# Performance work log

Hardware: AMD Instinct MI355X
Metric: run time of the kernel (lower is better)

## Reference

```python
"""Hybrid chunk-causal streaming-encoder trunk: 4 layers of parallel head groups.

Each layer is one sub-layer with a single mixer:
  x <- x + g(c) * W_out( concat[ FoX(h) * silu(gate_fox), MLA(h) * silu(gate_mla) ] )
  h  = RMSNorm(x) * (1 + scale(c)) + shift(c)
The FoX group holds 8 forgetting-attention heads and the MLA group holds 8
multi-head latent attention heads. One combined input projection feeds both groups
and one output projection merges them. A final RMSNorm closes the trunk.

Inputs:
  x         (BATCH, SEQ, D_MODEL) float32   residual stream
  c         (BATCH, D_MODEL)      float32   per-sequence conditioning vector
  positions (BATCH, SEQ)          int32     absolute frame positions (stream offset + index)
  per-layer parameters stacked on a leading DEPTH axis, plus final_g (D_MODEL,)
Output:
  (BATCH, SEQ, D_MODEL)
"""
import jax, jax.numpy as jnp
from jax import lax
import numpy as np

D_MODEL = 1024
BATCH = 8
SEQ = 4096
DEPTH = 4

CHUNK = 64
Q_BLOCK = 128

D_MIX = D_MODEL
FOX_HEADS = 8
FOX_HEAD_DIM = 64
FOX_W = FOX_HEADS * FOX_HEAD_DIM
MLA_HEADS = 8
MLA_NOPE = 64
MLA_ROPE = 32
MLA_V = 64
MLA_W = MLA_HEADS * MLA_V
Q_LORA = 256
KV_LORA = 128
ROPE_THETA = 10000.0
EPS = 1e-6

IN_SIZES = (FOX_W, FOX_W, FOX_W, FOX_HEADS, FOX_W,
            Q_LORA, KV_LORA, MLA_ROPE, MLA_W)
N_IN = FOX_W * 4 + FOX_HEADS + Q_LORA + KV_LORA + MLA_ROPE + MLA_W


def rms_norm(x, g):
    xf = x.astype(jnp.float32)
    y = xf * lax.rsqrt(jnp.mean(xf * xf, axis=-1, keepdims=True) + EPS) * g.astype(jnp.float32)
    return y.astype(x.dtype)


def to_blocks(a):
    b, s = a.shape[0], a.shape[1]
    return a.reshape((b, s // Q_BLOCK, Q_BLOCK) + a.shape[2:]).swapaxes(0, 1)


def from_blocks(a):
    nb, b, qb = a.shape[0], a.shape[1], a.shape[2]
    return a.swapaxes(0, 1).reshape((b, nb * qb) + a.shape[3:])


def apply_rope(t, cos, sin):
    tf = t.astype(jnp.float32)
    t1, t2 = jnp.split(tf, 2, axis=-1)
    out = jnp.concatenate([t1 * cos - t2 * sin, t2 * cos + t1 * sin], axis=-1)
    return out.astype(t.dtype)


def fox_attention(q, k, v, log_f):
    """Forgetting attention. q,k,v (B,S,H,Dh); log_f (B,S,H) float32.
    logit[t,s] = q_t.k_s / sqrt(Dh) + sum_{s<j<=t} log f_j, for s <= t (per-frame causal)."""
    s_len = q.shape[1]
    cum = jnp.cumsum(log_f, axis=1)
    cum_k = cum.transpose(0, 2, 1)
    key_idx = jnp.arange(s_len)
    scale = FOX_HEAD_DIM ** -0.5

    def block(args):
        qb, cum_qb, start = args
        s = jnp.einsum('bqhd,bkhd->bhqk', qb, k, preferred_element_type=jnp.float32) * scale
        s = s + cum_qb.transpose(0, 2, 1)[..., None] - cum_k[:, :, None, :]
        q_idx = start + jnp.arange(Q_BLOCK)
        mask = key_idx[None, :] <= q_idx[:, None]
        p = jax.nn.softmax(jnp.where(mask, s, -jnp.inf), axis=-1)
        return jnp.einsum('bhqk,bkhd->bqhd', p.astype(v.dtype), v)

    starts = jnp.arange(s_len // Q_BLOCK, dtype=jnp.int32) * Q_BLOCK
    out = lax.map(block, (to_blocks(q), to_blocks(cum), starts))
    return from_blocks(out)


def mla_attention(q_nope, q_rope, k_nope, k_rope, v):
    """Latent attention with decoupled rotary key, block-causal over CHUNK-sized chunks.
    q_nope/k_nope (B,S,H,NOPE); q_rope (B,S,H,ROPE); k_rope (B,S,ROPE) shared; v (B,S,H,V)."""
    s_len = q_nope.shape[1]
    key_chunk = jnp.arange(s_len) // CHUNK
    scale = (MLA_NOPE + MLA_ROPE) ** -0.5

    def block(args):
        qn, qr, start = args
        s = jnp.einsum('bqhd,bkhd->bhqk', qn, k_nope, preferred_element_type=jnp.float32)
        s = s + jnp.einsum('bqhr,bkr->bhqk', qr, k_rope, preferred_element_type=jnp.float32)
        q_chunk = (start + jnp.arange(Q_BLOCK)) // CHUNK
        mask = key_chunk[None, :] <= q_chunk[:, None]
        p = jax.nn.softmax(jnp.where(mask, s * scale, -jnp.inf), axis=-1)
        return jnp.einsum('bhqk,bkhd->bqhd', p.astype(v.dtype), v)

    starts = jnp.arange(s_len // Q_BLOCK, dtype=jnp.int32) * Q_BLOCK
    out = lax.map(block, (to_blocks(q_nope), to_blocks(q_rope), starts))
    return from_blocks(out)


def setup_inputs(seed: int = 0) -> dict:
    key = jax.random.key(seed)
    ks = jax.random.split(key, 16)
    f32 = jnp.float32
    x = jax.random.normal(ks[0], (BATCH, SEQ, D_MODEL), f32)
    c = jax.random.normal(ks[1], (BATCH, D_MODEL), f32)
    offset = jax.random.randint(ks[2], (BATCH,), 0, 16, dtype=jnp.int32) * CHUNK
    positions = (offset[:, None] + jnp.arange(SEQ, dtype=jnp.int32)[None, :]).astype(jnp.int32)
    norm_g = 1.0 + 0.02 * jax.random.normal(ks[3], (DEPTH, D_MODEL), f32)
    w_ada = 0.5 * jax.random.normal(ks[4], (DEPTH, D_MODEL, 3 * D_MODEL), f32) * D_MODEL ** -0.5
    b_ada = 0.02 * jax.random.normal(ks[5], (DEPTH, 3 * D_MODEL), f32)
    w_in = jax.random.normal(ks[6], (DEPTH, D_MODEL, N_IN), f32) * D_MODEL ** -0.5
    b_f = jax.random.uniform(ks[7], (DEPTH, FOX_HEADS), f32, 1.0, 4.0)
    q_norm_g = 1.0 + 0.02 * jax.random.normal(ks[8], (DEPTH, Q_LORA), f32)
    w_uq = jax.random.normal(ks[9], (DEPTH, Q_LORA, MLA_HEADS * (MLA_NOPE + MLA_ROPE)), f32) * Q_LORA ** -0.5
    kv_norm_g = 1.0 + 0.02 * jax.random.normal(ks[10], (DEPTH, KV_LORA), f32)
    w_ukv = jax.random.normal(ks[11], (DEPTH, KV_LORA, MLA_HEADS * (MLA_NOPE + MLA_V)), f32) * KV_LORA ** -0.5
    w_out = jax.random.normal(ks[12], (DEPTH, D_MIX, D_MODEL), f32) * D_MIX ** -0.5
    final_g = 1.0 + 0.02 * jax.random.normal(ks[13], (D_MODEL,), f32)
    return {"x": x, "c": c, "positions": positions, "norm_g": norm_g, "w_ada": w_ada,
            "b_ada": b_ada, "w_in": w_in, "b_f": b_f, "q_norm_g": q_norm_g, "w_uq": w_uq,
            "kv_norm_g": kv_norm_g, "w_ukv": w_ukv, "w_out": w_out, "final_g": final_g}


def reference(x, c, positions, norm_g, w_ada, b_ada, w_in, b_f, q_norm_g, w_uq,
              kv_norm_g, w_ukv, w_out, final_g):
    b, s_len, _ = x.shape
    splits = [int(i) for i in np.cumsum(IN_SIZES)[:-1]]

    inv_freq = 1.0 / (ROPE_THETA ** (jnp.arange(0, MLA_ROPE, 2, dtype=jnp.float32) / MLA_ROPE))
    ang = positions.astype(jnp.float32)[..., None] * inv_freq
    cos, sin = jnp.cos(ang), jnp.sin(ang)

    c_act = jax.nn.silu(c)
    for l in range(DEPTH):
        mod = c_act @ w_ada[l] + b_ada[l]
        shift, scale, gate = jnp.split(mod, 3, axis=-1)
        h = rms_norm(x, norm_g[l]) * (1.0 + scale[:, None, :]) + shift[:, None, :]

        z = h @ w_in[l]
        fq, fk, fv, ff, fg, q_lat, kv_lat, k_r, mg = jnp.split(z, splits, axis=-1)

        log_f = jax.nn.log_sigmoid(ff.astype(jnp.float32) + b_f[l].astype(jnp.float32))
        y_fox = fox_attention(fq.reshape(b, s_len, FOX_HEADS, FOX_HEAD_DIM),
                              fk.reshape(b, s_len, FOX_HEADS, FOX_HEAD_DIM),
                              fv.reshape(b, s_len, FOX_HEADS, FOX_HEAD_DIM), log_f)
        y_fox = y_fox.reshape(b, s_len, FOX_W) * jax.nn.silu(fg)

        q = (rms_norm(q_lat, q_norm_g[l]) @ w_uq[l]).reshape(b, s_len, MLA_HEADS, MLA_NOPE + MLA_ROPE)
        q_nope, q_rope = q[..., :MLA_NOPE], q[..., MLA_NOPE:]
        q_rope = apply_rope(q_rope, cos[:, :, None, :], sin[:, :, None, :])
        kv = (rms_norm(kv_lat, kv_norm_g[l]) @ w_ukv[l]).reshape(b, s_len, MLA_HEADS, MLA_NOPE + MLA_V)
        k_nope, v = kv[..., :MLA_NOPE], kv[..., MLA_NOPE:]
        k_rope = apply_rope(k_r, cos, sin)
        y_mla = mla_attention(q_nope, q_rope, k_nope, k_rope, v)
        y_mla = y_mla.reshape(b, s_len, MLA_W) * jax.nn.silu(mg)

        y = jnp.concatenate([y_fox, y_mla], axis=-1) @ w_out[l]
        x = x + gate[:, None, :] * y

    return rms_norm(x, final_g)
```

## Files before the change

kernel.hip:

```cpp
#include <hip/hip_runtime.h>
#include <hip/hip_cooperative_groups.h>
#include <cstdio>
#include <cstdint>
#include <cmath>
namespace cg = cooperative_groups;
__device__ __forceinline__ int otid(int wave_s) { int l; asm volatile("v_mbcnt_lo_u32_b32 %0, -1, 0\n\tv_mbcnt_hi_u32_b32 %0, -1, %0" : "=v"(l)); int w = wave_s; asm volatile("" : "+s"(w)); return (w << 6) | l; }
namespace pg8 {
#define PG8_LAS __attribute__((address_space(3)))
typedef unsigned short bf16_t;
typedef short bf16x8 __attribute__((ext_vector_type(8)));
typedef float f32x4 __attribute__((ext_vector_type(4)));
typedef unsigned u32x4 __attribute__((ext_vector_type(4)));
constexpr int BM = 256, BK = 64, HALF = 128, HTB = HALF * BK * 2  , STAGE_BYTES = 8 * HTB, NXCD = 8, WGM = 8;

__host__ __device__ __forceinline__ int lds_byte(int r, int c) { const int st = (r >> 4) * 2 + (c >> 5), rr = r & 15, cc = c & 31, ob = rr * 64 + cc * 2; return st * 1024 + (ob ^ (((ob >> 9) & 1) << 5)); }
__host__ __device__ __forceinline__ void stage_rc(int b, int& R, int& C) { const int st = b / 1024, sb = b % 1024, swz = sb ^ (((sb >> 9) & 1) << 5); R = (st >> 1) * 16 + swz / 64; C = (st & 1) * 32 + (swz % 64) / 2; }
__host__ __device__ __forceinline__ int perm32(int rho) { const int n = rho >> 4, i = rho & 15; return 8 * (i >> 2) + 4 * n + (i & 3); }

struct Unit { int pm, pn; };
struct Gemm { const bf16_t* A; const bf16_t* Bt; int M, N, K; };

struct StaticOrder {
    int nM, nN, nwg, G, c;
    __host__ __device__ void init(int M, int N, int G_, int c_) { nM = M / BM; nN = N / BM; nwg = nM * nN; G = G_; c = c_; }
// ... 218 lines not shown
            XB_SPIN(xb_ld(&bar[XB_XGEN(x)]) == gen, bar);
            __builtin_amdgcn_fence(__ATOMIC_ACQUIRE, "agent");
            asm volatile("s_waitcnt vmcnt(0)" ::: "memory");
        }
    }
    __syncthreads();
}

using pg8::Unit;
struct EpiIn {
    static constexpr bool PERM = false, AFTER_DRAIN = false;
    unsigned char* ws; const float* BF;
    __device__ __forceinline__ void operator()(const f32x4 (&acc)[2][2][4][2], const Unit& u, int wr, int wc, int fr, int fq) const {
        const int row0 = u.pm * 256 + wr * 64 + fr;
        bf16_t* QF = (bf16_t*)(ws + WS_QF); bf16_t* GATE = (bf16_t*)(ws + WS_GATE); bf16_t* QLAT = (bf16_t*)(ws + WS_QLAT); bf16_t* KVLAT = (bf16_t*)(ws + WS_KVLAT); bf16_t* KR = (bf16_t*)(ws + WS_KR);
        float* LOGF = (float*)(ws + WS_LOGF); float* SSQQ = (float*)(ws + WS_SSQQ); float* SSQK = (float*)(ws + WS_SSQK); const float* COS = (const float*)(ws + WS_COS); const float* SIN = (const float*)(ws + WS_SIN);
        if (u.pn == 8) {
#pragma unroll
            for (int ai = 0; ai < 2; ++ai)
#pragma unroll
                for (int m = 0; m < 4; ++m) {
                    float s = 0.f;
#pragma unroll
                    for (int bj = 0; bj < 2; ++bj)
#pragma unroll
                        for (int n = 0; n < 2; ++n) { const f32x4 x = acc[ai][bj][m][n]; s += (x[0] * x[0] + x[1] * x[1]) + (x[2] * x[2] + x[3] * x[3]); }
                    s += shx(s, 16, fq * 16 + fr); s += shx(s, 32, fq * 16 + fr);
                    if (fq == 0) SSQQ[(size_t)(row0 + ai * 128 + m * 16) * 4 + wc] = s;
                }
        } else if (u.pn == 9) {
#pragma unroll
            for (int ai = 0; ai < 2; ++ai)
#pragma unroll
                for (int m = 0; m < 4; ++m) {
                    float s = 0.f;
#pragma unroll
                    for (int n = 0; n < 2; ++n) { const f32x4 x = acc[ai][0][m][n]; s += (x[0] * x[0] + x[1] * x[1]) + (x[2] * x[2] + x[3] * x[3]); }
                    s += shx(s, 16, fq * 16 + fr); s += shx(s, 32, fq * 16 + fr);
                    if (fq == 0) SSQK[(size_t)(row0 + ai * 128 + m * 16) * 4 + wc] = s;
                }
        }
#pragma unroll
        for (int bj = 0; bj < 2; ++bj) {
            const int gcol = u.pn * 256 + bj * 128 + wc * 32;
            if (gcol < 1536) {
                const int seg = gcol >> 9; bf16_t* base = QF + (size_t)seg * ((WS_KF - WS_QF) / 2); const float sc = seg == 0 ? C2F : 1.f; const int c0 = (gcol & 511) + 4 * fq;
#pragma unroll
                for (int ai = 0; ai < 2; ++ai)
#pragma unroll
                    for (int m = 0; m < 4; ++m) { bf16_t* rp = base + (size_t)(row0 + ai * 128 + m * 16) * 512 + c0;
#pragma unroll
                        for (int n = 0; n < 2; ++n) *(u32x2*)(rp + 16 * n) = pk4(acc[ai][bj][m][n] * sc); }
            } else if (gcol < 2048 || (gcol >= 2464 && gcol < 2976)) {
                const int c0 = (gcol < 2048 ? gcol - 1536 : gcol - 2464 + 512) + 4 * fq;
#pragma unroll
                for (int ai = 0; ai < 2; ++ai)
#pragma unroll
                    for (int m = 0; m < 4; ++m) { bf16_t* rp = GATE + (size_t)(row0 + ai * 128 + m * 16) * 1024 + c0;
#pragma unroll
                        for (int n = 0; n < 2; ++n) *(u32x2*)(rp + 16 * n) = pk4(silu4(acc[ai][bj][m][n])); }
            } else if (gcol < 2304) {
                const int c0 = gcol - 2048 + 4 * fq;
#pragma unroll
                for (int ai = 0; ai < 2; ++ai)
#pragma unroll
                    for (int m = 0; m < 4; ++m) { bf16_t* rp = QLAT + (size_t)(row0 + ai * 128 + m * 16) * 256 + c0;
#pragma unroll
                        for (int n = 0; n < 2; ++n) *(u32x2*)(rp + 16 * n) = pk4(acc[ai][bj][m][n]); }
            } else if (gcol < 2432) {
                const int c0 = gcol - 2304 + 4 * fq;
#pragma unroll
                for (int ai = 0; ai < 2; ++ai)
#pragma unroll
                    for (int m = 0; m < 4; ++m) { bf16_t* rp = KVLAT + (size_t)(row0 + ai * 128 + m * 16) * 128 + c0;
#pragma unroll
                        for (int n = 0; n < 2; ++n) *(u32x2*)(rp + 16 * n) = pk4(acc[ai][bj][m][n]); }
            } else if (gcol < 2464) {
#pragma unroll
                for (int ai = 0; ai < 2; ++ai)
#pragma unroll
                    for (int m = 0; m < 4; ++m) { const size_t row = (size_t)(row0 + ai * 128 + m * 16);
                        const f32x4 cs = *(const f32x4*)(COS + row * 16 + 4 * fq), sn = *(const f32x4*)(SIN + row * 16 + 4 * fq);
                        const f32x4 t1 = acc[ai][bj][m][0], t2 = acc[ai][bj][m][1];
                        const f32x4 o1 = t1 * cs - t2 * sn, o2 = t2 * cs + t1 * sn;
                        bf16_t* rp = KR + row * 32 + 4 * fq; *(u32x2*)(rp) = pk4(o1); *(u32x2*)(rp + 16) = pk4(o2); if (m & 1) asm volatile("" ::: "memory"); }
            } else if (gcol == 2976) {
                if (fq < 2) {
                    const f32x4 bfv = *(const f32x4*)(BF + 4 * fq);
#pragma unroll
                    for (int ai = 0; ai < 2; ++ai)
#pragma unroll
                        for (int m = 0; m < 4; ++m) { const size_t row = (size_t)(row0 + ai * 128 + m * 16); const f32x4 v = acc[ai][bj][m][0] + bfv;
                            *(f32x4*)(LOGF + row * 8 + 4 * fq) = (f32x4){logsig_f(v[0]), logsig_f(v[1]), logsig_f(v[2]), logsig_f(v[3])}; }
                }
            }
        }
    }
};
struct EpiQ {
    static constexpr bool PERM = false, AFTER_DRAIN = false;
    unsigned char* ws;
    __device__ __forceinline__ void operator()(const f32x4 (&acc)[2][2][4][2], const Unit& u, int wr, int wc, int fr, int fq) const {
        const int row0 = u.pm * 256 + wr * 64 + fr;
        const float* SSQ = (const float*)(ws + WS_SSQQ); const float* COS = (const float*)(ws + WS_COS); const float* SIN = (const float*)(ws + WS_SIN); bf16_t* QM = (bf16_t*)(ws + WS_QM);
        float rs[2][4];
#pragma unroll
        for (int ai = 0; ai < 2; ++ai)
#pragma unroll
            for (int m = 0; m < 4; ++m) { const f32x4 s = *(const f32x4*)(SSQ + (size_t)(row0 + ai * 128 + m * 16) * 4); rs[ai][m] = rsqrtf(((s[0] + s[1]) + (s[2] + s[3])) * (1.f / 256.f) + EPS_) * C2M; }
#pragma unroll
        for (int bj = 0; bj < 2; ++bj) {
            const int gcol = u.pn * 256 + bj * 128 + wc * 32; const bool rope = ((gcol >> 5) % 3) == 2;
#pragma unroll
            for (int ai = 0; ai < 2; ++ai)
#pragma unroll
                for (int m = 0; m < 4; ++m) { const size_t row = (size_t)(row0 + ai * 128 + m * 16);
                    f32x4 v0 = acc[ai][bj][m][0] * rs[ai][m], v1 = acc[ai][bj][m][1] * rs[ai][m];
                    if (rope) { const f32x4 cs = *(const f32x4*)(COS + row * 16 + 4 * fq), sn = *(const f32x4*)(SIN + row * 16 + 4 * fq);
                        const f32x4 o1 = v0 * cs - v1 * sn, o2 = v1 * cs + v0 * sn; v0 = o1; v1 = o2; }
                    bf16_t* rp = QM + row * 768 + gcol + 4 * fq; *(u32x2*)(rp) = pk4(v0); *(u32x2*)(rp + 16) = pk4(v1); if (m & 1) asm volatile("" ::: "memory"); }
        }
    }
};
struct EpiKV {
    static constexpr bool PERM = false, AFTER_DRAIN = false;
    unsigned char* ws;
    __device__ __forceinline__ void operator()(const f32x4 (&acc)[2][2][4][2], const Unit& u, int wr, int wc, int fr, int fq) const {
        const int row0 = u.pm * 256 + wr * 64 + fr;
        const float* SSQ = (const float*)(ws + WS_SSQK); bf16_t* KM = (bf16_t*)(ws + WS_KM);
        float rs[2][4];
#pragma unroll
        for (int ai = 0; ai < 2; ++ai)
#pragma unroll
            for (int m = 0; m < 4; ++m) { const f32x4 s = *(const f32x4*)(SSQ + (size_t)(row0 + ai * 128 + m * 16) * 4); rs[ai][m] = rsqrtf(((s[0] + s[1]) + (s[2] + s[3])) * (1.f / 128.f) + EPS_); }
#pragma unroll
        for (int bj = 0; bj < 2; ++bj) {
            const int gcol = u.pn * 256 + bj * 128 + wc * 32; const int head = gcol >> 7, within = gcol & 127;
            bf16_t* base = KM + (within < 64 ? (size_t)0 : (size_t)((WS_VM - WS_KM) / 2)); const int c0 = head * 64 + (within & 63) + 4 * fq;
#pragma unroll
            for (int ai = 0; ai < 2; ++ai)
#pragma unroll
                for (int m = 0; m < 4; ++m) { bf16_t* rp = base + (size_t)(row0 + ai * 128 + m * 16) * 512 + c0;
#pragma unroll
                    for (int n = 0; n < 2; ++n) *(u32x2*)(rp + 16 * n) = pk4(acc[ai][bj][m][n] * rs[ai][m]); }
        }
    }
};
struct EpiOut {
    static constexpr bool PERM = false, AFTER_DRAIN = false;
    const float* XIN; float* XOUT; const float* MODG;
    __device__ __forceinline__ void operator()(const f32x4 (&acc)[2][2][4][2], const Unit& u, int wr, int wc, int fr, int fq) const {
        const int row0 = u.pm * 256 + wr * 64 + fr; const int b = (u.pm * 256) >> 12;
#pragma unroll
        for (int bj = 0; bj < 2; ++bj)
#pragma unroll
            for (int n = 0; n < 2; ++n) { const int col = u.pn * 256 + bj * 128 + wc * 32 + 16 * n + 4 * fq; const f32x4 g4 = *(const f32x4*)(MODG + (size_t)b * 3072 + col);
#pragma unroll
                for (int ai = 0; ai < 2; ++ai)
#pragma unroll
                    for (int m = 0; m < 4; ++m) { const size_t off = (size_t)(row0 + ai * 128 + m * 16) * 1024 + col; const f32x4 xi = *(const f32x4*)(XIN + off); *(f32x4*)(XOUT + off) = xi + g4 * acc[ai][bj][m][n]; } asm volatile("" ::: "memory"); }
    }
};

__device__ __forceinline__ int crow(int r, int hi) { return (r & 3) + 8 * (r >> 2) + 4 * hi; }
__device__ __forceinline__ bf16x8 vtr2(const LAS unsigned char* p) {
    const v4i16_t lo = __builtin_amdgcn_ds_read_tr16_b64_v4i16((LAS v4i16_t*)p), hi = __builtin_amdgcn_ds_read_tr16_b64_v4i16((LAS v4i16_t*)(p + 512));
    return (bf16x8){lo[0], lo[1], lo[2], lo[3], hi[0], hi[1], hi[2], hi[3]};
}
constexpr int AT_KBUF = 13312, AT_OFF_V = 2 * AT_KBUF, AT_OFF_CK = AT_OFF_V + 2 * 8192, AT_OFF_WS = AT_OFF_CK + 512;

template <bool MLA>
__device__ __forceinline__ void attn_unit(LAS unsigned char* lds, int b, int h, int qb, unsigned char* ws, int wave_s) {
    constexpr int DQK = MLA ? 96 : 64, NDS = DQK / 16, KROW = MLA ? 208 : 144, QP = MLA ? 768 : 512;
    const bf16_t* Q = (const bf16_t*)(ws + (MLA ? WS_QM : WS_QF)); const bf16_t* K = (const bf16_t*)(ws + (MLA ? WS_KM : WS_KF)); const bf16_t* V = (const bf16_t*)(ws + (MLA ? WS_VM : WS_VF));
    const bf16_t* KRp = (const bf16_t*)(ws + WS_KR); const float* CUM = (const float*)(ws + WS_CUM); const bf16_t* GATE = (const bf16_t*)(ws + WS_GATE); bf16_t* Y = (bf16_t*)(ws + WS_H);
    const int tid = otid(wave_s), lane = tid & 63, r32 = lane & 31, hi = lane >> 5; const int wid = __builtin_amdgcn_readfirstlane(tid >> 6);
    const int par = (wid >> 2) & 1;
    const int q0 = qb * 256, qw0 = q0 + wid * 32; const size_t rowbase = (size_t)b * SEQ;
    const int NT = q0 / 64 + 4;
    bf16x8 qr[NDS];
    { const bf16_t* qp = Q + (rowbase + qw0 + r32) * QP + h * DQK + hi * 8;
#pragma unroll
      for (int ds = 0; ds < NDS; ++ds) qr[ds] = *(const bf16x8*)(qp + ds * 16); }
    const int krow = tid >> 3, kch = tid & 7;
    const bf16_t* kgu = K + rowbase * 512 + h * 64; const unsigned koff = (unsigned)(krow * 512 + kch * 8); const int kdst = krow * KROW + kch * 16;
    const bf16_t* krgu = KRp + rowbase * 32; const unsigned kroff = (unsigned)((tid >> 2) * 32 + (tid & 3) * 8); const int krdst = (tid >> 2) * KROW + 128 + (tid & 3) * 16;
    const int vdh = tid >> 8, vrow = (tid >> 2) & 63, vc4 = tid & 3;
    const bf16_t* vgu = V + rowbase * 512 + h * 64; const unsigned voff = (unsigned)(vrow * 512 + vdh * 32 + vc4 * 8); const int vdst = AT_OFF_V + vdh * 4096 + vrow * 64 + vc4 * 16;
    const float* ckgu = CUM + (size_t)(b * 8 + h) * SEQ; const unsigned ckoff = (unsigned)(tid & 63);
    u32x4 kreg, krreg = (u32x4){0u, 0u, 0u, 0u}, vreg; float ckreg = 0.f;
#define AT_LOADK(t) do { kreg = *(const u32x4*)(kgu + (size_t)(t) * 64 * 512 + koff); \
        if (MLA) { if (tid < 256) krreg = *(const u32x4*)(krgu + (size_t)(t) * 64 * 32 + kroff); } else { if (tid < 64) ckreg = -ckgu[(size_t)(t) * 64 + ckoff]; } } while (0)
#define AT_STOREK(bf) do { *(LAS u32x4*)(lds + (bf) * AT_KBUF + kdst) = kreg; \
        if (MLA) { if (tid < 256) *(LAS u32x4*)(lds + (bf) * AT_KBUF + krdst) = krreg; } else { if (tid < 64) *(LAS float*)(lds + AT_OFF_CK + (bf) * 256 + tid * 4) = ckreg; } } while (0)
#define AT_LOADV(t) do { vreg = *(const u32x4*)(vgu + (size_t)(t) * 64 * 512 + voff); } while (0)
#define AT_STOREV(bf) do { *(LAS u32x4*)(lds + (bf) * 8192 + vdst) = vreg; } while (0)
    float mhat = -1e30f, lsum = 0.f; f32x16 o0 = {}, o1 = {};
    const int vb = AT_OFF_V + ((lane >> 4) & 1) * 32 + (lane & 3) * 8 + (4 * hi + ((lane & 15) >> 2)) * 64;
#define AT_QK(P0, P1, t_, MASKOK) do { const int bf_ = (t_) & 1; \
        if (!MLA) { _Pragma("unroll") for (int g = 0; g < 4; ++g) { const f32x4 c0 = *(const LAS f32x4*)(lds + AT_OFF_CK + bf_ * 256 + (8 * g + 4 * hi) * 4), c1 = *(const LAS f32x4*)(lds + AT_OFF_CK + bf_ * 256 + (32 + 8 * g + 4 * hi) * 4); \
                _Pragma("unroll") for (int e = 0; e < 4; ++e) { P0[4 * g + e] = c0[e]; P1[4 * g + e] = c1[e]; } } } \
        else { P0 = (f32x16){}; P1 = (f32x16){}; } \
        const LAS unsigned char* kb_ = lds + bf_ * AT_KBUF + r32 * KROW + hi * 16; \
        _Pragma("unroll") for (int ds = 0; ds < NDS; ++ds) { \
            const bf16x8 kf0 = *(const LAS bf16x8*)(kb_ + ds * 32), kf1 = *(const LAS bf16x8*)(kb_ + 32 * KROW + ds * 32); \
            P0 = __builtin_amdgcn_mfma_f32_32x32x16_bf16(kf0, qr[ds], P0, 0, 0, 0); \
            P1 = __builtin_amdgcn_mfma_f32_32x32x16_bf16(kf1, qr[ds], P1, 0, 0, 0); } \
        if (MASKOK && !MLA && (t_) * 64 + 63 > qw0) { const int q_ = qw0 + r32; \
            _Pragma("unroll") for (int r = 0; r < 16; ++r) { const int kv = (t_) * 64 + crow(r, hi); if (kv > q_) P0[r] = -INFINITY; if (kv + 32 > q_) P1[r] = -INFINITY; } } } while (0)
#define AT_SMPV(P0, P1, t_) do { const int bf_ = (t_) & 1; \
        float ra = fmaxf(fmaxf(P0[0], P0[1]), P1[0]), rb = fmaxf(fmaxf(P0[2], P0[3]), P1[1]); ra = fmaxf(fmaxf(ra, P1[2]), P1[3]); \
        _Pragma("unroll") for (int r = 4; r < 16; r += 4) { ra = fmaxf(fmaxf(ra, P0[r]), P0[r + 1]); rb = fmaxf(fmaxf(rb, P0[r + 2]), P0[r + 3]); ra = fmaxf(fmaxf(ra, P1[r]), P1[r + 1]); rb = fmaxf(fmaxf(rb, P1[r + 2]), P1[r + 3]); } \
        float rm = fmaxf(ra, rb); { auto rr = __builtin_amdgcn_permlane32_swap(__float_as_uint(rm), __float_as_uint(rm), false, false); rm = fmaxf(__uint_as_float(rr[0]), __uint_as_float(rr[1])); } \
        if (__any(rm > mhat + 16.f)) { \
            const float mnew = fmaxf(mhat, rm), alpha = __builtin_amdgcn_exp2f(mhat - mnew); \
            lsum *= alpha; mhat = mnew; \
            _Pragma("unroll") for (int r = 0; r < 16; ++r) { o0[r] *= alpha; o1[r] *= alpha; } } \
        float sacc = 0.f; \
        _Pragma("unroll") for (int r = 0; r < 16; ++r) { P0[r] = __builtin_amdgcn_exp2f(P0[r] - mhat); P1[r] = __builtin_amdgcn_exp2f(P1[r] - mhat); sacc += P0[r] + P1[r]; } \
        lsum += sacc; \
        u32x4 pw[4]; \
        _Pragma("unroll") for (int s = 0; s < 2; ++s) { \
            pw[s]     = (u32x4){cvtpk_s(P0[8 * s], P0[8 * s + 1]), cvtpk_s(P0[8 * s + 2], P0[8 * s + 3]), cvtpk_s(P0[8 * s + 4], P0[8 * s + 5]), cvtpk_s(P0[8 * s + 6], P0[8 * s + 7])}; \
            pw[2 + s] = (u32x4){cvtpk_s(P1[8 * s], P1[8 * s + 1]), cvtpk_s(P1[8 * s + 2], P1[8 * s + 3]), cvtpk_s(P1[8 * s + 4], P1[8 * s + 5]), cvtpk_s(P1[8 * s + 6], P1[8 * s + 7])}; } \
        const LAS unsigned char* vp_ = lds + vb + bf_ * 8192; \
        _Pragma("unroll") for (int s = 0; s < 4; ++s) { \
            const bf16x8 pa = __builtin_bit_cast(bf16x8, pw[s]); \
            const bf16x8 v0 = vtr2(vp_ + s * 1024), v1 = vtr2(vp_ + 4096 + s * 1024); \
            o0 = __builtin_amdgcn_mfma_f32_32x32x16_bf16(v0, pa, o0, 0, 0, 0); \
            o1 = __builtin_amdgcn_mfma_f32_32x32x16_bf16(v1, pa, o1, 0, 0, 0); } } while (0)
#define AT_STEP(PAR, C0, C1, N0, N1, t_) do { \
        if ((t_) + 2 < NT) AT_LOADK((t_) + 2); if ((t_) + 1 < NT) AT_LOADV((t_) + 1); \
        const bool actN_ = ((t_) + 1 < NT) && (((t_) + 1) * 64 <= qw0), actC_ = ((t_) * 64 <= qw0); \
        __builtin_amdgcn_sched_barrier(0); \
        if (PAR == 0) { if (actN_) AT_QK(N0, N1, (t_) + 1, true); if (actC_) AT_SMPV(C0, C1, t_); } \
        else          { if (actC_) AT_SMPV(C0, C1, t_); if (actN_) AT_QK(N0, N1, (t_) + 1, true); } \
        __builtin_amdgcn_sched_barrier(0); \
        if ((t_) + 2 < NT) AT_STOREK((t_) & 1); if ((t_) + 1 < NT) AT_STOREV(((t_) + 1) & 1); \
        __syncthreads(); } while (0)
#define AT_STEADY(PAR, C0, C1, N0, N1, t_) do { \
        AT_LOADK((t_) + 2); AT_LOADV((t_) + 1); \
        __builtin_amdgcn_sched_barrier(0); \
        if (PAR == 0) { AT_QK(N0, N1, (t_) + 1, false); AT_SMPV(C0, C1, t_); \
            _Pragma("unroll") for (int i_ = 0; i_ < 2 * NDS; ++i_) { __builtin_amdgcn_sched_group_barrier(0x008, 1, 0); __builtin_amdgcn_sched_group_barrier(0x002, 12, 0); } } \
        else          { AT_SMPV(C0, C1, t_); AT_QK(N0, N1, (t_) + 1, false); \
            _Pragma("unroll") for (int i_ = 0; i_ < 2 * NDS; ++i_) { __builtin_amdgcn_sched_group_barrier(0x002, 12, 0); __builtin_amdgcn_sched_group_barrier(0x008, 1, 0); } } \
        __builtin_amdgcn_sched_barrier(0); \
        AT_STOREK((t_) & 1); AT_STOREV(((t_) + 1) & 1); \
        __syncthreads(); } while (0)
    f32x16 sa0, sa1, sb0, sb1;
    __syncthreads();
    AT_LOADK(0); AT_LOADV(0); AT_STOREK(0); AT_STOREV(0); AT_LOADK(1); AT_STOREK(1);
    __syncthreads();
    AT_QK(sa0, sa1, 0, true);
    __syncthreads();
    int t = 0;
    if (par == 0) {
        for (; t + 6 < NT; t += 2) { AT_STEADY(0, sa0, sa1, sb0, sb1, t); AT_STEADY(0, sb0, sb1, sa0, sa1, t + 1); }
        for (; t < NT; t += 2) { AT_STEP(0, sa0, sa1, sb0, sb1, t); AT_STEP(0, sb0, sb1, sa0, sa1, t + 1); }
    } else {
        for (; t + 6 < NT; t += 2) { AT_STEADY(1, sa0, sa1, sb0, sb1, t); AT_STEADY(1, sb0, sb1, sa0, sa1, t + 1); }
        for (; t < NT; t += 2) { AT_STEP(1, sa0, sa1, sb0, sb1, t); AT_STEP(1, sb0, sb1, sa0, sa1, t + 1); }
    }
#undef AT_LOADK
#undef AT_STOREK
#undef AT_LOADV
#undef AT_STOREV
#undef AT_QK
#undef AT_SMPV
#undef AT_STEP
#undef AT_STEADY
    float lt; { auto rr = __builtin_amdgcn_permlane32_swap(__float_as_uint(lsum), __float_as_uint(lsum), false, false); lt = __uint_as_float(rr[0]) + __uint_as_float(rr[1]); }
    const float rl = __builtin_amdgcn_rcpf(lt);
    const size_t ob = (rowbase + qw0 + r32) * 1024 + (MLA ? 512 : 0) + h * 64 + 4 * hi;
#pragma unroll
    for (int g = 0; g < 4; ++g) {
        const u32x2 ga = *(const u32x2*)(GATE + ob + 8 * g), gb = *(const u32x2*)(GATE + ob + 32 + 8 * g);
        f32x4 a = (f32x4){o0[4 * g], o0[4 * g + 1], o0[4 * g + 2], o0[4 * g + 3]} * rl, c = (f32x4){o1[4 * g], o1[4 * g + 1], o1[4 * g + 2], o1[4 * g + 3]} * rl;
        a = a * (f32x4){__builtin_bit_cast(float, ga.x << 16), __builtin_bit_cast(float, ga.x & 0xffff0000u), __builtin_bit_cast(float, ga.y << 16), __builtin_bit_cast(float, ga.y & 0xffff0000u)};
        c = c * (f32x4){__builtin_bit_cast(float, gb.x << 16), __builtin_bit_cast(float, gb.x & 0xffff0000u), __builtin_bit_cast(float, gb.y << 16), __builtin_bit_cast(float, gb.y & 0xffff0000u)};
        *(u32x2*)(Y + ob + 8 * g) = pk4(a); *(u32x2*)(Y + ob + 32 + 8 * g) = pk4(c);
    }
}

template <int MODE>
__device__ __forceinline__ void transpose_item(const float* __restrict__ W, int K, int Nsrc, int Ndst, bf16_t* __restrict__ WT, const float* __restrict__ kscale, LAS float* scr, int item, int lane) {
    const int nblk = Ndst / 32, kb = item / nblk, nb = item % nblk, k0 = 64 * kb, n0 = 32 * nb;
    const int nd = n0 + (lane & 31); int ns = nd; bool valid = true;
    if (MODE == 1) { if (nd < 1536) ns = nd; else if (nd < 2976) ns = nd + 8; else if (nd < 2984) ns = nd - 1440; else { ns = 0; valid = false; } }
#pragma unroll 8
    for (int i = 0; i < 32; ++i) { const int kk = 2 * i + (lane >> 5); float v = valid ? W[(size_t)(k0 + kk) * Nsrc + ns] : 0.f; if (kscale) v *= kscale[k0 + kk]; scr[kk * 33 + (lane & 31)] = v; }
    LDS_WAIT();
    const int c = lane & 7;
#pragma unroll
    for (int j = 0; j < 4; ++j) { const int n = (lane >> 3) + 8 * j; const LAS float* s = scr + (8 * c) * 33 + n;
        u32x4 o; o.x = pk2(s[0 * 33], s[1 * 33]); o.y = pk2(s[2 * 33], s[3 * 33]); o.z = pk2(s[4 * 33], s[5 * 33]); o.w = pk2(s[6 * 33], s[7 * 33]);
        *(u32x4*)(WT + (size_t)(n0 + n) * K + k0 + 8 * c) = o; }
    LDS_WAIT();
}

struct Args { const void* in[14]; float* out; unsigned char* ws; };

__global__ void __launch_bounds__(512) mk_fwd(Args args) {
    extern __shared__ __attribute__((aligned(16))) unsigned char smem[];
    LAS unsigned char* lds = (LAS unsigned char*)smem;
    cg::grid_group grid = cg::this_grid();
    const int wave_s = __builtin_amdgcn_readfirstlane((int)threadIdx.x >> 6);
    const int G = gridDim.x, bx = blockIdx.x, NGW = G * 8;
    unsigned char* ws = args.ws; float* X = args.out;
    float* MOD = (float*)(ws + WS_MOD);
    unsigned* bar = (unsigned*)ws;
    volatile LAS unsigned* bst = (volatile LAS unsigned*)(lds + 131072);
    { const int t0 = otid(wave_s); if (t0 < 2) bst[t0] = 0u; __syncthreads(); if (t0 == 0) (void)xb_add(&bar[XB_XCNT(xb_xcc_id())], 1u); }
#define GRID_BAR() xcd_barrier(bar, bst, otid(wave_s))

    {
        const int tid = otid(wave_s), lane = tid & 63; const int wave = __builtin_amdgcn_readfirstlane(tid >> 6); const int gw = bx * 8 + wave;
        const float* c_in = (const float*)args.in[1]; const int* pos_in = (const int*)args.in[2];
        const float* w_ada = (const float*)args.in[4]; const float* b_ada = (const float*)args.in[5];
        const float* w_in = (const float*)args.in[6]; const float* q_norm_g = (const float*)args.in[8];
        const float* w_uq = (const float*)args.in[9]; const float* kv_norm_g = (const float*)args.in[10]; const float* w_ukv = (const float*)args.in[11];
        const float* w_out = (const float*)args.in[12];
        bf16_t* WIN = (bf16_t*)(ws + WS_WIN); bf16_t* WOUT = (bf16_t*)(ws + WS_WOUT); bf16_t* WUQ = (bf16_t*)(ws + WS_WUQ); bf16_t* WUKV = (bf16_t*)(ws + WS_WUKV);
        float* COS = (float*)(ws + WS_COS); float* SIN = (float*)(ws + WS_SIN);
        for (int unit = bx; unit < DEPTH * 48; unit += G) {
            LAS float* cact = (LAS float*)lds; LAS float* red = (LAS float*)(lds + 32768);
            const int l = unit / 48, n = (unit % 48) * 64 + lane;
            for (int i = tid; i < NB * DM; i += 512) cact[i] = silu_f(c_in[i]);
            __syncthreads();
            float a[8];
#pragma unroll
            for (int b = 0; b < 8; ++b) a[b] = 0.f;
            const float* wp = w_ada + ((size_t)l * DM + 128 * wave) * 3072 + n;
#pragma unroll 4
            for (int kk = 0; kk < 128; ++kk) { const float wv = wp[(size_t)kk * 3072];
#pragma unroll
                for (int b = 0; b < 8; ++b) a[b] += cact[b * DM + 128 * wave + kk] * wv; }
#pragma unroll
            for (int b = 0; b < 8; ++b) red[(wave * 8 + b) * 64 + lane] = a[b];
            __syncthreads();
            { float s = b_ada[l * 3072 + n];
#pragma unroll
              for (int w2 = 0; w2 < 8; ++w2) s += red[(w2 * 8 + wave) * 64 + lane];
              MOD[(size_t)(l * 8 + wave) * 3072 + n] = s; }
            __syncthreads();
        }
        { LAS float* scr = (LAS float*)(lds + 49152) + wave * (64 * 33);
          constexpr int I_IN = 16 * 96, I_OUT = 16 * 32, I_UQ = 4 * 24, I_UKV = 2 * 32, I_L = I_IN + I_OUT + I_UQ + I_UKV;
          for (int it = gw; it < DEPTH * I_L; it += NGW) {
              const int l = it / I_L; int r = it % I_L;
              if (r < I_IN) { transpose_item<1>(w_in + (size_t)l * DM * NIN, DM, NIN, NINP, WIN + (size_t)l * NINP * DM, nullptr, scr, r, lane); continue; } r -= I_IN;
              if (r < I_OUT) { transpose_item<0>(w_out + (size_t)l * DM * DM, DM, DM, DM, WOUT + (size_t)l * DM * DM, nullptr, scr, r, lane); continue; } r -= I_OUT;
              if (r < I_UQ) { transpose_item<0>(w_uq + (size_t)l * 256 * 768, 256, 768, 768, WUQ + (size_t)l * 768 * 256, q_norm_g + l * 256, scr, r, lane); continue; } r -= I_UQ;
              transpose_item<0>(w_ukv + (size_t)l * 128 * 1024, 128, 1024, 1024, WUKV + (size_t)l * 1024 * 128, kv_norm_g + l * 128, scr, r, lane);
          } }
        for (int idx = bx * 512 + tid; idx < MTOK * 16; idx += G * 512) {
            const int tok = idx >> 4, i = idx & 15;
            const float inv = 1.0f / powf(10000.0f, (float)(2 * i) * (1.0f / 32.0f));
            const float ang = (float)pos_in[tok] * inv; float sn, cs; sincosf(ang, &sn, &cs);
            COS[idx] = cs; SIN[idx] = sn;
        }
    }

    grid.sync();
    for (int l = 0; l <= DEPTH; ++l) {
        if (l > 0) GRID_BAR();
        {
            const int tid = otid(wave_s), lane = tid & 63; const int wave = __builtin_amdgcn_readfirstlane(tid >> 6); const int gw = bx * 8 + wave;
            const bool fin = (l == DEPTH);
            const float* xs = (l == 0) ? (const float*)args.in[0] : X; const float* gsrc = fin ? (const float*)args.in[13] : (const float*)args.in[3] + l * DM;
            bf16_t* H = (bf16_t*)(ws + WS_H);
            for (int r0 = gw * 16; r0 < MTOK; r0 += NGW * 16) {
                const int b = r0 >> 12;
                f32x4 gs[4], sh[4];
#pragma unroll
                for (int j = 0; j < 4; ++j) { const int col = 4 * lane + 256 * j; const f32x4 g = *(const f32x4*)(gsrc + col);
                    if (fin) { gs[j] = g; sh[j] = (f32x4){0.f, 0.f, 0.f, 0.f}; }
                    else { const f32x4 sc = *(const f32x4*)(MOD + (size_t)(l * 8 + b) * 3072 + 1024 + col); gs[j] = g * (sc + 1.0f); sh[j] = *(const f32x4*)(MOD + (size_t)(l * 8 + b) * 3072 + col); } }
                for (int rr = 0; rr < 16; ++rr) {
                    const size_t row = (size_t)(r0 + rr);
                    f32x4 v[4]; float ss = 0.f;
#pragma unroll
                    for (int j = 0; j < 4; ++j) { v[j] = *(const f32x4*)(xs + row * DM + 4 * lane + 256 * j); ss += (v[j][0] * v[j][0] + v[j][1] * v[j][1]) + (v[j][2] * v[j][2] + v[j][3] * v[j][3]); }
                    const float rstd = rsqrtf(wave_sum(ss, lane) * (1.f / DM) + EPS_);
                    if (fin) {
#pragma unroll
                        for (int j = 0; j < 4; ++j) *(f32x4*)(X + row * DM + 4 * lane + 256 * j) = v[j] * rstd * gs[j];
                    } else {
#pragma unroll
                        for (int j = 0; j < 4; ++j) *(u32x2*)(H + row * DM + 4 * lane + 256 * j) = pk4(v[j] * rstd * gs[j] + sh[j]);
                    }
                }
            }
        }
        if (l == DEPTH) break;
        GRID_BAR();
        {
            pg8::Gemm g{(const bf16_t*)(ws + WS_H), (const bf16_t*)(ws + WS_WIN) + (size_t)l * NINP * DM, MTOK, NINP, DM}; pg8::StaticOrder S; S.init(MTOK, NINP, G, bx);
            EpiIn E{ws, (const float*)args.in[7] + l * 8};
            pg8::gemm_phase<EpiIn, pg8::StaticOrder, true, true>(lds, g, S, E, wave_s);
        }
        GRID_BAR();
        {
            const int tid = otid(wave_s), lane = tid & 63; const int wave = __builtin_amdgcn_readfirstlane(tid >> 6);
            const float* LOGF = (const float*)(ws + WS_LOGF); float* CUM = (float*)(ws + WS_CUM);
            for (int u = bx; u < 64; u += G) {
                LAS float* wsum = (LAS float*)lds;
                const float* lf = LOGF + (size_t)(u >> 3) * SEQ * 8 + (u & 7);
                float v[8]; float s = 0.f;
#pragma unroll
                for (int i = 0; i < 8; ++i) { s += lf[(size_t)(8 * tid + i) * 8]; v[i] = s; }
                float incl = s;
#pragma unroll
                for (int off = 1; off < 64; off <<= 1) { const float t = shup(incl, off, lane); if (lane >= off) incl += t; }
                if (lane == 63) wsum[wave] = incl;
                __syncthreads();
                float base = 0.f;
                for (int w2 = 0; w2 < wave; ++w2) base += wsum[w2];
                const float excl = base + incl - s;
#pragma unroll
                for (int i = 0; i < 8; ++i) CUM[(size_t)u * SEQ + 8 * tid + i] = (excl + v[i]) * LOG2E;
                __syncthreads();
            }
        }
        { pg8::Gemm g{(const bf16_t*)(ws + WS_QLAT), (const bf16_t*)(ws + WS_WUQ) + (size_t)l * 768 * 256, MTOK, 768, 256}; pg8::StaticOrder S; S.init(MTOK, 768, G, bx);
          EpiQ E{ws};
          pg8::gemm_phase<EpiQ, pg8::StaticOrder, true, true>(lds, g, S, E, wave_s); }
        __syncthreads();
        { pg8::Gemm g{(const bf16_t*)(ws + WS_KVLAT), (const bf16_t*)(ws + WS_WUKV) + (size_t)l * 1024 * 128, MTOK, 1024, 128}; pg8::StaticOrder S; S.init(MTOK, 1024, G, bx);
          EpiKV E{ws};
          pg8::gemm_phase<EpiKV, pg8::StaticOrder, true, true>(lds, g, S, E, wave_s); }
        GRID_BAR();
        {
            const int vcu = (G % 8 == 0) ? (bx % 8) * (G / 8) + bx / 8 : bx;
            for (int u = vcu; u < 2048; u += G) {
                const int i = u & 255, j = u >> 8; const int bh = i >> 2, s = i & 3, jj = j & 3;
                const int qb = (jj == 0) ? 15 - s : (jj == 1) ? 8 + s : (jj == 2) ? 7 - s : s;
                if (j < 4) attn_unit<true>(lds, bh >> 3, bh & 7, qb, ws, wave_s);
                else attn_unit<false>(lds, bh >> 3, bh & 7, qb, ws, wave_s);
            }
        }
        GRID_BAR();
        {
            pg8::Gemm g{(const bf16_t*)(ws + WS_H), (const bf16_t*)(ws + WS_WOUT) + (size_t)l * DM * DM, MTOK, DM, DM}; pg8::StaticOrder S; S.init(MTOK, DM, G, bx);
            EpiOut E{l == 0 ? (const float*)args.in[0] : X, X, MOD + (size_t)l * 8 * 3072 + 2048};
            pg8::gemm_phase<EpiOut, pg8::StaticOrder, true, true>(lds, g, S, E, wave_s);
        }
    }
}

extern "C" void kernel_launch(void* const* d_in, const int* in_sizes, int n_in, void* d_out, int out_size, void* d_ws, size_t ws_size, hipStream_t stream) {
    static int grid = 0;
    if (grid == 0) {
        if (n_in != 14 || out_size != MTOK * DM || ws_size < WS_END) { fprintf(stderr, "kernel_launch: unexpected shapes (n_in %d, out %d, ws %zu)\n", n_in, out_size, ws_size); grid = -1; return; }
        int dev = 0, cus = 0, per_cu = 0;
        (void)hipGetDevice(&dev); (void)hipDeviceGetAttribute(&cus, hipDeviceAttributeMultiprocessorCount, dev);
        (void)hipFuncSetAttribute((const void*)mk_fwd, hipFuncAttributeMaxDynamicSharedMemorySize, LDS_BYTES);
        if (hipOccupancyMaxActiveBlocksPerMultiprocessor(&per_cu, (const void*)mk_fwd, 512, LDS_BYTES) != hipSuccess || per_cu < 1) per_cu = 1;
        (void)hipGetLastError();
        grid = cus * per_cu;
    }
    if (grid < 0) return;
    (void)hipMemsetAsync(d_ws, 0, 16384, stream);
    Args a{};
    for (int i = 0; i < 14; ++i) a.in[i] = d_in[i];
    a.out = (float*)d_out; a.ws = (unsigned char*)d_ws;
    void* kargs[] = {&a};
    hipError_t e = hipLaunchCooperativeKernel((const void*)mk_fwd, dim3(grid), dim3(512), kargs, LDS_BYTES, stream);
    if (e != hipSuccess) fprintf(stderr, "cooperative launch failed: %s (grid %d)\n", hipGetErrorString(e), grid);
}
```

Measured before the change: 4.044 ms.

## Batch loads in output epilogue and attention QK, unroll prep loops

The residual-add epilogue now issues all XIN loads for a column block before any stores. Every attention wave is forced onto the parity-0 schedule, using a new QK variant that loads K fragments in two batches ahead of the MFMAs, separated by a scheduling barrier. The weight-transpose and adaLN projection loops are unrolled more. These changes aim to raise memory-level parallelism and hide LDS latency, at the cost of higher register pressure and dropping the alternating-parity interleave between waves.

```diff
diff --git a/kernel.hip b/kernel.hip
--- a/kernel.hip
+++ b/kernel.hip
@@ -394,13 +394,21 @@
     __device__ __forceinline__ void operator()(const f32x4 (&acc)[2][2][4][2], const Unit& u, int wr, int wc, int fr, int fq) const {
         const int row0 = u.pm * 256 + wr * 64 + fr; const int b = (u.pm * 256) >> 12;
 #pragma unroll
-        for (int bj = 0; bj < 2; ++bj)
-#pragma unroll
-            for (int n = 0; n < 2; ++n) { const int col = u.pn * 256 + bj * 128 + wc * 32 + 16 * n + 4 * fq; const f32x4 g4 = *(const f32x4*)(MODG + (size_t)b * 3072 + col);
-#pragma unroll
-                for (int ai = 0; ai < 2; ++ai)
-#pragma unroll
-                    for (int m = 0; m < 4; ++m) { const size_t off = (size_t)(row0 + ai * 128 + m * 16) * 1024 + col; const f32x4 xi = *(const f32x4*)(XIN + off); *(f32x4*)(XOUT + off) = xi + g4 * acc[ai][bj][m][n]; } asm volatile("" ::: "memory"); }
+        for (int bj = 0; bj < 2; ++bj) {
+            const int col = u.pn * 256 + bj * 128 + wc * 32 + 4 * fq;
+            const f32x4 g0 = *(const f32x4*)(MODG + (size_t)b * 3072 + col), g1 = *(const f32x4*)(MODG + (size_t)b * 3072 + col + 16);
+            f32x4 xi[2][4][2];
+#pragma unroll
+            for (int ai = 0; ai < 2; ++ai)
+#pragma unroll
+                for (int m = 0; m < 4; ++m) { const size_t off = (size_t)(row0 + ai * 128 + m * 16) * 1024 + col; xi[ai][m][0] = *(const f32x4*)(XIN + off); xi[ai][m][1] = *(const f32x4*)(XIN + off + 16); }
+#pragma unroll
+            for (int ai = 0; ai < 2; ++ai)
+#pragma unroll
+                for (int m = 0; m < 4; ++m) { const size_t off = (size_t)(row0 + ai * 128 + m * 16) * 1024 + col;
+                    *(f32x4*)(XOUT + off) = xi[ai][m][0] + g0 * acc[ai][bj][m][0]; *(f32x4*)(XOUT + off + 16) = xi[ai][m][1] + g1 * acc[ai][bj][m][1]; }
+            asm volatile("" ::: "memory");
+        }
     }
 };
 
@@ -417,7 +425,7 @@
     const bf16_t* Q = (const bf16_t*)(ws + (MLA ? WS_QM : WS_QF)); const bf16_t* K = (const bf16_t*)(ws + (MLA ? WS_KM : WS_KF)); const bf16_t* V = (const bf16_t*)(ws + (MLA ? WS_VM : WS_VF));
     const bf16_t* KRp = (const bf16_t*)(ws + WS_KR); const float* CUM = (const float*)(ws + WS_CUM); const bf16_t* GATE = (const bf16_t*)(ws + WS_GATE); bf16_t* Y = (bf16_t*)(ws + WS_H);
     const int tid = otid(wave_s), lane = tid & 63, r32 = lane & 31, hi = lane >> 5; const int wid = __builtin_amdgcn_readfirstlane(tid >> 6);
-    const int par = (wid >> 2) & 1;
+    const int par = 0;
     const int q0 = qb * 256, qw0 = q0 + wid * 32; const size_t rowbase = (size_t)b * SEQ;
     const int NT = q0 / 64 + 4;
     bf16x8 qr[NDS];
@@ -448,6 +456,19 @@
             const bf16x8 kf0 = *(const LAS bf16x8*)(kb_ + ds * 32), kf1 = *(const LAS bf16x8*)(kb_ + 32 * KROW + ds * 32); \
             P0 = __builtin_amdgcn_mfma_f32_32x32x16_bf16(kf0, qr[ds], P0, 0, 0, 0); \
             P1 = __builtin_amdgcn_mfma_f32_32x32x16_bf16(kf1, qr[ds], P1, 0, 0, 0); } \
+        if (MASKOK && !MLA && (t_) * 64 + 63 > qw0) { const int q_ = qw0 + r32; \
+            _Pragma("unroll") for (int r = 0; r < 16; ++r) { const int kv = (t_) * 64 + crow(r, hi); if (kv > q_) P0[r] = -INFINITY; if (kv + 32 > q_) P1[r] = -INFINITY; } } } while (0)
+#define AT_QKF(P0, P1, t_, MASKOK) do { const int bf_ = (t_) & 1; \
+        if (!MLA) { _Pragma("unroll") for (int g = 0; g < 4; ++g) { const f32x4 c0 = *(const LAS f32x4*)(lds + AT_OFF_CK + bf_ * 256 + (8 * g + 4 * hi) * 4), c1 = *(const LAS f32x4*)(lds + AT_OFF_CK + bf_ * 256 + (32 + 8 * g + 4 * hi) * 4); \
+                _Pragma("unroll") for (int e = 0; e < 4; ++e) { P0[4 * g + e] = c0[e]; P1[4 * g + e] = c1[e]; } } } \
+        else { P0 = (f32x16){}; P1 = (f32x16){}; } \
+        const LAS unsigned char* kb_ = lds + bf_ * AT_KBUF + r32 * KROW + hi * 16; \
+        _Pragma("unroll") for (int hb = 0; hb < 2; ++hb) { bf16x8 kf_[NDS]; \
+            _Pragma("unroll") for (int d2 = 0; d2 < NDS / 2; ++d2) { const int ds = hb * (NDS / 2) + d2; kf_[2 * d2] = *(const LAS bf16x8*)(kb_ + ds * 32); kf_[2 * d2 + 1] = *(const LAS bf16x8*)(kb_ + 32 * KROW + ds * 32); } \
+            __builtin_amdgcn_sched_barrier(0); \
+            _Pragma("unroll") for (int d2 = 0; d2 < NDS / 2; ++d2) { const int ds = hb * (NDS / 2) + d2; \
+                P0 = __builtin_amdgcn_mfma_f32_32x32x16_bf16(kf_[2 * d2], qr[ds], P0, 0, 0, 0); \
+                P1 = __builtin_amdgcn_mfma_f32_32x32x16_bf16(kf_[2 * d2 + 1], qr[ds], P1, 0, 0, 0); } } \
         if (MASKOK && !MLA && (t_) * 64 + 63 > qw0) { const int q_ = qw0 + r32; \
             _Pragma("unroll") for (int r = 0; r < 16; ++r) { const int kv = (t_) * 64 + crow(r, hi); if (kv > q_) P0[r] = -INFINITY; if (kv + 32 > q_) P1[r] = -INFINITY; } } } while (0)
 #define AT_SMPV(P0, P1, t_) do { const int bf_ = (t_) & 1; \
@@ -483,8 +504,7 @@
 #define AT_STEADY(PAR, C0, C1, N0, N1, t_) do { \
         AT_LOADK((t_) + 2); AT_LOADV((t_) + 1); \
         __builtin_amdgcn_sched_barrier(0); \
-        if (PAR == 0) { AT_QK(N0, N1, (t_) + 1, false); AT_SMPV(C0, C1, t_); \
-            _Pragma("unroll") for (int i_ = 0; i_ < 2 * NDS; ++i_) { __builtin_amdgcn_sched_group_barrier(0x008, 1, 0); __builtin_amdgcn_sched_group_barrier(0x002, 12, 0); } } \
+        if (PAR == 0) { AT_QKF(N0, N1, (t_) + 1, false); AT_SMPV(C0, C1, t_); } \
         else          { AT_SMPV(C0, C1, t_); AT_QK(N0, N1, (t_) + 1, false); \
             _Pragma("unroll") for (int i_ = 0; i_ < 2 * NDS; ++i_) { __builtin_amdgcn_sched_group_barrier(0x002, 12, 0); __builtin_amdgcn_sched_group_barrier(0x008, 1, 0); } } \
         __builtin_amdgcn_sched_barrier(0); \
@@ -509,6 +529,7 @@
 #undef AT_LOADV
 #undef AT_STOREV
 #undef AT_QK
+#undef AT_QKF
 #undef AT_SMPV
 #undef AT_STEP
 #undef AT_STEADY
@@ -530,7 +551,7 @@
     const int nblk = Ndst / 32, kb = item / nblk, nb = item % nblk, k0 = 64 * kb, n0 = 32 * nb;
     const int nd = n0 + (lane & 31); int ns = nd; bool valid = true;
     if (MODE == 1) { if (nd < 1536) ns = nd; else if (nd < 2976) ns = nd + 8; else if (nd < 2984) ns = nd - 1440; else { ns = 0; valid = false; } }
-#pragma unroll 8
+#pragma unroll 32
     for (int i = 0; i < 32; ++i) { const int kk = 2 * i + (lane >> 5); float v = valid ? W[(size_t)(k0 + kk) * Nsrc + ns] : 0.f; if (kscale) v *= kscale[k0 + kk]; scr[kk * 33 + (lane & 31)] = v; }
     LDS_WAIT();
     const int c = lane & 7;
@@ -574,7 +595,7 @@
 #pragma unroll
             for (int b = 0; b < 8; ++b) a[b] = 0.f;
             const float* wp = w_ada + ((size_t)l * DM + 128 * wave) * 3072 + n;
-#pragma unroll 4
+#pragma unroll 16
             for (int kk = 0; kk < 128; ++kk) { const float wv = wp[(size_t)kk * 3072];
 #pragma unroll
                 for (int b = 0; b < 8; ++b) a[b] += cact[b * DM + 128 * wave + kk] * wv; }
```

Measured after the change: 3.924 ms. 1.03x faster.
